# Performance work log

Hardware: AMD Instinct MI355X
Metric: run time of the kernel (lower is better)

## Reference

```python
import math
import jax, jax.numpy as jnp
from jax import lax

D_MODEL = 2048
BATCH = 1
SEQ = 8192
DEPTH = 4
DEC_BATCH = 4
DEC_SEQ = 2048

HEAD_DIM = 128
NA_HEADS = D_MODEL // HEAD_DIM
NA_WIN_ROWS = 8
NA_WIN_COLS = 16
GRID_W = 64
DIL_CONFIGS = ((128, 1), (512, 4), (2048, 16))
NB_GROUPS = len(DIL_CONFIGS)
NB_HEADS = D_MODEL // HEAD_DIM
T5_BUCKETS = 32
T5_MAX_DIST = 1024
X_HEADS = 4
N_MEM = 256
D_FF = 4 * D_MODEL
N_A_LAYERS = (DEPTH + 1) // 2
N_B_LAYERS = DEPTH // 2
RMS_EPS = 1e-6
NEG_INF = -1e30
ATTN_SCALE = 1.0 / math.sqrt(HEAD_DIM)


def rmsnorm(x, g):
    x32 = x.astype(jnp.float32)
    y = x32 * lax.rsqrt(jnp.mean(x32 * x32, axis=-1, keepdims=True) + RMS_EPS)
    return (y * g.astype(jnp.float32)).astype(x.dtype)


def t5_bucket(rel):
    nb = T5_BUCKETS // 2
    max_exact = nb // 2
    ret = jnp.where(rel > 0, nb, 0)
    n = jnp.abs(rel)
    n_f = jnp.maximum(n, 1).astype(jnp.float32)
    large = max_exact + (jnp.log(n_f / max_exact) / math.log(T5_MAX_DIST / max_exact)
                         * (nb - max_exact)).astype(jnp.int32)
    large = jnp.minimum(large, nb - 1)
    return ret + jnp.where(n < max_exact, n, large)


def neighborhood_mixer(h, w_qkv, qn, kn, rpb, w_o):
    bn, s, _ = h.shape
    rows = s // GRID_W
    kh = min(NA_WIN_ROWS, rows)
    qkv = (h @ w_qkv).reshape(bn, s, 3, NA_HEADS, HEAD_DIM)
    q = rmsnorm(qkv[:, :, 0], qn)
    k = rmsnorm(qkv[:, :, 1], kn)
    v = qkv[:, :, 2]
    r = jnp.arange(rows)
    rs = jnp.clip(r - kh // 2, 0, rows - kh)
    key_rows = rs[:, None] + jnp.arange(kh)[None, :]
    c = jnp.arange(GRID_W)
    cs = jnp.clip(c - NA_WIN_COLS // 2, 0, GRID_W - NA_WIN_COLS)
    col_ok = (c[None, :] >= cs[:, None]) & (c[None, :] < cs[:, None] + NA_WIN_COLS)
    qg = q.reshape(bn, rows, GRID_W, NA_HEADS, HEAD_DIM)
    kg = k.reshape(bn, rows, GRID_W, NA_HEADS, HEAD_DIM)[:, key_rows].reshape(bn, rows, kh * GRID_W, NA_HEADS, HEAD_DIM)
    vg = v.reshape(bn, rows, GRID_W, NA_HEADS, HEAD_DIM)[:, key_rows].reshape(bn, rows, kh * GRID_W, NA_HEADS, HEAD_DIM)
    logits = jnp.einsum('brqhd,brkhd->brhqk', qg, kg).astype(jnp.float32) * ATTN_SCALE
    dr = key_rows - r[:, None] + (NA_WIN_ROWS - 1)
    dc = jnp.clip(c[None, :] - c[:, None], -(NA_WIN_COLS - 1), NA_WIN_COLS - 1) + (NA_WIN_COLS - 1)
    bias = rpb[:, dr][..., dc]
    bias = bias.transpose(1, 0, 3, 2, 4).reshape(rows, NA_HEADS, GRID_W, kh * GRID_W)
    mask = jnp.tile(col_ok, (1, kh))
    logits = jnp.where(mask, logits + bias.astype(jnp.float32)[None], NEG_INF)
    p = jax.nn.softmax(logits, axis=-1).astype(v.dtype)
    o = jnp.einsum('brhqk,brkhd->brqhd', p, vg).reshape(bn, s, NA_HEADS * HEAD_DIM)
    return o @ w_o


def dilated_group_attn(q, k, v, t5_g, dil, radius):
    bn, s, nh, dh = q.shape
    L = s // dil
    n = bn * dil

    def to_res(t):
        return t.reshape(bn, L, dil, nh, dh).transpose(0, 2, 1, 3, 4).reshape(n, L, nh, dh)

    q, k, v = to_res(q), to_res(k), to_res(v)
    blk = radius
    nb = -(-L // blk)
    lp = nb * blk
    qp = jnp.pad(q, ((0, 0), (0, lp - L), (0, 0), (0, 0))).reshape(n, nb, blk, nh, dh)

    def windows(t):
        tp = jnp.pad(t, ((0, 0), (radius, lp - L + radius), (0, 0), (0, 0))).reshape(n, nb + 2, blk, nh, dh)
        return jnp.concatenate([tp[:, :nb], tp[:, 1:nb + 1], tp[:, 2:nb + 2]], axis=2)

    kw, vw = windows(k), windows(v)
    i = jnp.arange(blk)
    j = jnp.arange(3 * blk)
    dm = j[None, :] - blk - i[:, None]
    key_idx = jnp.arange(nb)[:, None] * blk - radius + j[None, :]
    valid = (jnp.abs(dm) <= radius)[None] & ((key_idx >= 0) & (key_idx < L))[:, None, :]
    bias = t5_g[t5_bucket(dm * dil)].transpose(2, 0, 1).astype(jnp.float32)
    logits = jnp.einsum('nbqhd,nbkhd->nbhqk', qp, kw).astype(jnp.float32) * ATTN_SCALE + bias[None, None]
    logits = jnp.where(valid[None, :, None], logits, NEG_INF)
    m = jnp.max(logits, axis=-1, keepdims=True)
    p = jnp.exp(logits - m)
    den = jnp.sum(p, axis=-1, keepdims=True)
    o = jnp.einsum('nbhqk,nbkhd->nbqhd', (p / den).astype(v.dtype), vw)
    lse = (m + jnp.log(den))[..., 0].transpose(0, 1, 3, 2)
    o = o.reshape(n, lp, nh, dh)[:, :L]
    lse = lse.reshape(n, lp, nh)[:, :L]
    o = o.reshape(bn, dil, L, nh, dh).transpose(0, 2, 1, 3, 4).reshape(bn, s, nh, dh)
    lse = lse.reshape(bn, dil, L, nh).transpose(0, 2, 1, 3).reshape(bn, s, nh)
    return o, lse


def dilated_mixer(h, w_qkv, qn, kn, t5_table, w_o):
    bn, s, _ = h.shape
    qkv = (h @ w_qkv).reshape(bn, s, NB_GROUPS, 3, NB_HEADS, HEAD_DIM)
    outs, lses = [], []
    for g, (window, dil) in enumerate(DIL_CONFIGS):
        q = rmsnorm(qkv[:, :, g, 0], qn[g])
        k = rmsnorm(qkv[:, :, g, 1], kn[g])
        v = qkv[:, :, g, 2]
        o, lse = dilated_group_attn(q, k, v, t5_table[:, g], dil, window // (2 * dil))
        outs.append(o)
        lses.append(lse)
    wts = jax.nn.softmax(jnp.stack(lses, axis=0), axis=0)
    o = jnp.sum(wts[..., None].astype(outs[0].dtype) * jnp.stack(outs, axis=0), axis=0)
    return o.reshape(bn, s, NB_HEADS * HEAD_DIM) @ w_o


def memory_cross_attn(h, mem_n, w_q, w_kv, qn, kn, w_o):
    bn, s, _ = h.shape
    nm = mem_n.shape[1]
    q = rmsnorm((h @ w_q).reshape(bn, s, X_HEADS, HEAD_DIM), qn)
    kv = (mem_n @ w_kv).reshape(bn, nm, 2, X_HEADS, HEAD_DIM)
    k = rmsnorm(kv[:, :, 0], kn)
    v = kv[:, :, 1]
    logits = jnp.einsum('bshd,bmhd->bhsm', q, k).astype(jnp.float32) * ATTN_SCALE
    p = jax.nn.softmax(logits, axis=-1).astype(v.dtype)
    o = jnp.einsum('bhsm,bmhd->bshd', p, v).reshape(bn, s, X_HEADS * HEAD_DIM)
    return o @ w_o


def sqrelu_mlp(h, w_up, w_down):
    a = jax.nn.relu(h @ w_up)
    return (a * a) @ w_down


def trunk(x, mem, g_mix, g_cross, g_mem, g_mlp, w_qkv_a, q_norm_a, k_norm_a, rpb_a, w_o_a,
          w_qkv_b, q_norm_b, k_norm_b, t5_table, w_o_b, w_q_x, w_kv_x, q_norm_x, k_norm_x, w_o_x,
          w_up, w_down):
    for i in range(DEPTH):
        h = rmsnorm(x, g_mix[i])
        li = i // 2
        if i % 2 == 0:
            x = x + neighborhood_mixer(h, w_qkv_a[li], q_norm_a[li], k_norm_a[li], rpb_a[li], w_o_a[li])
        else:
            x = x + dilated_mixer(h, w_qkv_b[li], q_norm_b[li], k_norm_b[li], t5_table, w_o_b[li])
        h = rmsnorm(x, g_cross[i])
        m = rmsnorm(mem, g_mem[i])
        x = x + memory_cross_attn(h, m, w_q_x[i], w_kv_x[i], q_norm_x[i], k_norm_x[i], w_o_x[i])
        h = rmsnorm(x, g_mlp[i])
        x = x + sqrelu_mlp(h, w_up[i], w_down[i])
    return x


def setup_inputs(seed: int = 0) -> dict:
    key = jax.random.key(seed)
    ks = jax.random.split(key, 32)

    def nrm(k, shape, scale):
        return jax.random.normal(k, shape, jnp.float32) * scale

    def gain(k, shape):
        return 1.0 + nrm(k, shape, 0.05)

    d = D_MODEL
    return {
        "x_prompt": nrm(ks[0], (BATCH, SEQ, d), 1.0),
        "x_sample": nrm(ks[1], (DEC_BATCH, DEC_SEQ, d), 1.0),
        "mem_prompt": nrm(ks[2], (BATCH, N_MEM, d), 1.0),
        "mem_sample": nrm(ks[3], (DEC_BATCH, N_MEM, d), 1.0),
        "g_mix": gain(ks[4], (DEPTH, d)),
        "g_cross": gain(ks[5], (DEPTH, d)),
        "g_mem": gain(ks[6], (DEPTH, d)),
        "g_mlp": gain(ks[7], (DEPTH, d)),
        "w_qkv_a": nrm(ks[8], (N_A_LAYERS, d, 3 * NA_HEADS * HEAD_DIM), d ** -0.5),
        "q_norm_a": gain(ks[9], (N_A_LAYERS, HEAD_DIM)),
        "k_norm_a": gain(ks[10], (N_A_LAYERS, HEAD_DIM)),
        "rpb_a": nrm(ks[11], (N_A_LAYERS, NA_HEADS, 2 * NA_WIN_ROWS - 1, 2 * NA_WIN_COLS - 1), 0.1),
        "w_o_a": nrm(ks[12], (N_A_LAYERS, NA_HEADS * HEAD_DIM, d), (NA_HEADS * HEAD_DIM) ** -0.5),
        "w_qkv_b": nrm(ks[13], (N_B_LAYERS, d, NB_GROUPS * 3 * NB_HEADS * HEAD_DIM), d ** -0.5),
        "q_norm_b": gain(ks[14], (N_B_LAYERS, NB_GROUPS, HEAD_DIM)),
        "k_norm_b": gain(ks[15], (N_B_LAYERS, NB_GROUPS, HEAD_DIM)),
        "t5_table": nrm(ks[16], (T5_BUCKETS, NB_GROUPS, NB_HEADS), 0.1),
        "w_o_b": nrm(ks[17], (N_B_LAYERS, NB_HEADS * HEAD_DIM, d), (NB_HEADS * HEAD_DIM) ** -0.5),
        "w_q_x": nrm(ks[18], (DEPTH, d, X_HEADS * HEAD_DIM), d ** -0.5),
        "w_kv_x": nrm(ks[19], (DEPTH, d, 2 * X_HEADS * HEAD_DIM), d ** -0.5),
        "q_norm_x": gain(ks[20], (DEPTH, HEAD_DIM)),
        "k_norm_x": gain(ks[21], (DEPTH, HEAD_DIM)),
        "w_o_x": nrm(ks[22], (DEPTH, X_HEADS * HEAD_DIM, d), (X_HEADS * HEAD_DIM) ** -0.5),
        "w_up": nrm(ks[23], (DEPTH, d, D_FF), d ** -0.5),
        "w_down": nrm(ks[24], (DEPTH, D_FF, d), D_FF ** -0.5),
    }


def reference(x_prompt, x_sample, mem_prompt, mem_sample, g_mix, g_cross, g_mem, g_mlp,
              w_qkv_a, q_norm_a, k_norm_a, rpb_a, w_o_a, w_qkv_b, q_norm_b, k_norm_b, t5_table, w_o_b,
              w_q_x, w_kv_x, q_norm_x, k_norm_x, w_o_x, w_up, w_down):
    y_prompt = trunk(x_prompt, mem_prompt, g_mix, g_cross, g_mem, g_mlp, w_qkv_a, q_norm_a, k_norm_a,
                     rpb_a, w_o_a, w_qkv_b, q_norm_b, k_norm_b, t5_table, w_o_b, w_q_x, w_kv_x,
                     q_norm_x, k_norm_x, w_o_x, w_up, w_down)
    y_sample = trunk(x_sample, mem_sample, g_mix, g_cross, g_mem, g_mlp, w_qkv_a, q_norm_a, k_norm_a,
                     rpb_a, w_o_a, w_qkv_b, q_norm_b, k_norm_b, t5_table, w_o_b, w_q_x, w_kv_x,
                     q_norm_x, k_norm_x, w_o_x, w_up, w_down)
    return (y_prompt, y_sample)
```

## Files before the change

### kernel.hip

```cpp
#include <hip/hip_runtime.h>
#include <cstdio>
#include <cstdint>
namespace pg8 {
#define PG8_LAS __attribute__((address_space(3)))
typedef unsigned short bf16_t;
typedef short bf16x8 __attribute__((ext_vector_type(8)));
typedef float f32x4 __attribute__((ext_vector_type(4)));
typedef unsigned u32x4 __attribute__((ext_vector_type(4)));
constexpr int BM = 256, BK = 64, HALF = 128, HTB = HALF * BK * 2  , STAGE_BYTES = 8 * HTB, NXCD = 8, WGM = 4;

__host__ __device__ __forceinline__ int lds_byte(int r, int c) { const int st = (r >> 4) * 2 + (c >> 5), rr = r & 15, cc = c & 31, ob = rr * 64 + cc * 2; return st * 1024 + (ob ^ (((ob >> 9) & 1) << 5)); }
__host__ __device__ __forceinline__ void stage_rc(int b, int& R, int& C) { const int st = b / 1024, sb = b % 1024, swz = sb ^ (((sb >> 9) & 1) << 5); R = (st >> 1) * 16 + swz / 64; C = (st & 1) * 32 + (swz % 64) / 2; }
__host__ __device__ __forceinline__ int perm32(int rho) { const int n = rho >> 4, i = rho & 15; return 8 * (i >> 2) + 4 * n + (i & 3); }

struct Unit { int pm, pn, ko; };
struct Gemm { const bf16_t* A; const bf16_t* Bt; int M, N, K, ld; };

struct StaticOrder {
    int nM, nN, nwg, G, c, wgm;
    __host__ __device__ void init(int M, int N, int G_, int c_, int wgm_ = WGM) { nM = M / BM; nN = N / BM; nwg = nM * nN; G = G_; c = c_; wgm = wgm_; }
    __host__ __device__ bool next(int i, Unit& u) const {
        const long L = (long)i * G + c; if (L >= nwg) return false;
        int wgid = (int)L; { const int q = nwg / NXCD, r = nwg % NXCD, xcd = wgid % NXCD, off = wgid / NXCD; wgid = (xcd < r ? xcd * (q + 1) : r * (q + 1) + (xcd - r) * q) + off; }
        const int nig = wgm * nN, gid = wgid / nig, fm = gid * wgm, gsz = (nM - fm) < wgm ? (nM - fm) : wgm;
// ... 508 lines not shown
        for (int c = 0; c < NC; ++c) {
            const int nj = (P::NCAND - 64 * c) < 64 ? (P::NCAND - 64 * c) : 64;
            for (int jj = 0; jj < nj; ++jj) {
                const int ktok = __shfl(kt[c], jj); const float pj = __shfl(sc[c], jj) * inv;
                const unsigned vw = *(const GAS unsigned*)(p.V + (size_t)ktok * p.ld + h * HD + 2 * lane);
                o0 += pj * bflo(vw); o1 += pj * bfhi(vw);
            }
        }
        *(GAS unsigned*)(p.O + (size_t)m * p.ldo + h * HD + 2 * lane) = pk2(o0, o1);
        if (p.lse != nullptr && lane == 0) p.lse[(size_t)m * 16 + h] = mx + __logf(l);
    }
}

namespace at {
using bf16x8 = __attribute__((ext_vector_type(8))) short;
using s16x4  = __attribute__((ext_vector_type(4))) short;
using f32x16 = __attribute__((ext_vector_type(16))) float;
using u32x4  = __attribute__((ext_vector_type(4))) unsigned;
#define KSWZ(row, colB) ((row) * 256 + ((colB) ^ (((row) & 7) << 4)))
#define SBAR() __builtin_amdgcn_sched_barrier(0)
constexpr int SHM_V = 16384, SHM_K = 16384;
constexpr int A_V = 0, A_K = 2 * SHM_V, A_OST = 65536;
constexpr int A_WS = LDSCTL_OFF + 1024, A_GQ = A_WS + 8 * 256, A_TB = A_GQ + 512, A_TB0 = A_TB + 256;
static_assert(A_TB0 + 4 * 640 <= LDS_BYTES, "attention LDS map");
constexpr float NEGM = -1e30f;
__device__ __forceinline__ int crow(int r, int hi) { return (r & 3) + 8 * (r >> 2) + 4 * hi; }
__device__ __forceinline__ unsigned cvtpk(float lo, float hi) { unsigned r; asm volatile("v_cvt_pk_bf16_f32 %0, %1, %2" : "=v"(r) : "v"(lo), "v"(hi)); return r; }
__device__ __forceinline__ float pl32_max(float v) { auto rr = __builtin_amdgcn_permlane32_swap(__float_as_uint(v), __float_as_uint(v), false, false); return fmaxf(__uint_as_float(rr[0]), __uint_as_float(rr[1])); }
__device__ __forceinline__ float pl32_sum(float v) { auto rr = __builtin_amdgcn_permlane32_swap(__float_as_uint(v), __float_as_uint(v), false, false); return __uint_as_float(rr[0]) + __uint_as_float(rr[1]); }
__device__ __forceinline__ int v_st(int k, int c) { const int kk = (k & ~0xC) | ((k & 4) << 1) | ((k & 8) >> 1); return ((kk >> 3) * 4 + (c >> 5)) * 512 + ((kk & 7) * 32 + (c & 31)) * 2; }
__device__ __forceinline__ int v_rd_base(int lane) { return ((lane & 3) << 3) | (((lane >> 2) & 3) << 6) | (((lane >> 4) & 1) << 5) | (((lane >> 5) & 1) << 8); }
constexpr int v_rd_off(int d0, int ks, int half) { return d0 * 512 + ks * 4096 + half * 2048; }
template <int OFF> __device__ __forceinline__ s16x4 tr_read(int vb) { s16x4 r; asm volatile("ds_read_b64_tr_b16 %0, %1 offset:%2" : "=&v"(r) : "v"(vb), "i"(OFF) : "memory"); return r; }
template <int D0> __device__ __forceinline__ void pv_one(f32x16& od, int vb, bf16x8 pa0, bf16x8 pa1, bf16x8 pa2, bf16x8 pa3) {
  const s16x4 l0 = tr_read<v_rd_off(D0, 0, 0)>(vb), h0 = tr_read<v_rd_off(D0, 0, 1)>(vb), l1 = tr_read<v_rd_off(D0, 1, 0)>(vb), h1 = tr_read<v_rd_off(D0, 1, 1)>(vb);
  const s16x4 l2 = tr_read<v_rd_off(D0, 2, 0)>(vb), h2 = tr_read<v_rd_off(D0, 2, 1)>(vb), l3 = tr_read<v_rd_off(D0, 3, 0)>(vb), h3 = tr_read<v_rd_off(D0, 3, 1)>(vb);
  asm volatile("s_waitcnt lgkmcnt(0)" ::: "memory"); SBAR();
#define PK(L, H) (bf16x8){L[0], L[1], L[2], L[3], H[0], H[1], H[2], H[3]}
  od = __builtin_amdgcn_mfma_f32_32x32x16_bf16(pa0, PK(l0, h0), od, 0, 0, 0);
  od = __builtin_amdgcn_mfma_f32_32x32x16_bf16(pa1, PK(l1, h1), od, 0, 0, 0);
  od = __builtin_amdgcn_mfma_f32_32x32x16_bf16(pa2, PK(l2, h2), od, 0, 0, 0);
  od = __builtin_amdgcn_mfma_f32_32x32x16_bf16(pa3, PK(l3, h3), od, 0, 0, 0);
#undef PK
}
__device__ __forceinline__ void qkt(f32x16& p0, f32x16& p1, const LAS unsigned char* Ks, const bf16x8 (&qf)[8], int r32, int hi) {
  bf16x8 kb0[2], kb1[2]; int kx[4];
#pragma unroll
  for (int k = 0; k < 4; ++k) kx[k] = KSWZ(r32, (k * 16 + hi * 8) * 2);
#define QKT_LOAD(d0_, s_) do { const LAS unsigned char* kp_ = Ks + kx[(d0_) & 3] + ((d0_) >> 2) * 128; kb0[s_] = *(const LAS bf16x8*)kp_; kb1[s_] = *(const LAS bf16x8*)(kp_ + 8192); } while (0)
  QKT_LOAD(0, 0); QKT_LOAD(1, 1);
  SBAR();
#pragma unroll
  for (int d0 = 0; d0 < 8; ++d0) { const int sl = d0 & 1;
    p0 = __builtin_amdgcn_mfma_f32_32x32x16_bf16(kb0[sl], qf[d0], p0, 0, 0, 0); p1 = __builtin_amdgcn_mfma_f32_32x32x16_bf16(kb1[sl], qf[d0], p1, 0, 0, 0);
    SBAR();
    if (d0 + 2 < 8) { QKT_LOAD(d0 + 2, sl); SBAR(); } }
#undef QKT_LOAD
}
template <int CTRL> __device__ __forceinline__ float dppf(float v) { return __builtin_bit_cast(float, __builtin_amdgcn_update_dpp(0, __builtin_bit_cast(int, v), CTRL, 0xf, 0xf, true)); }
__device__ __forceinline__ float row16_sum(float v) { v += dppf<0xB1>(v); v += dppf<0x4E>(v); v += dppf<0x141>(v); v += dppf<0x140>(v); return v; }
__device__ __forceinline__ u32x4 knorm(u32x4 w, float epsv) {
  float f[8]; float ss = 0.f;
#pragma unroll
  for (int e = 0; e < 4; ++e) { f[2 * e] = bflo(w[e]); f[2 * e + 1] = bfhi(w[e]); ss += f[2 * e] * f[2 * e] + f[2 * e + 1] * f[2 * e + 1]; }
  ss = row16_sum(ss);
  const float rs = __builtin_amdgcn_rsqf(ss * (1.f / HD) + epsv);
  u32x4 o;
#pragma unroll
  for (int e = 0; e < 4; ++e) o[e] = cvtpk(f[2 * e] * rs, f[2 * e + 1] * rs);
  return o;
}
__device__ __forceinline__ float u64f(u64 v) { return (float)(unsigned)(v >> 32) * 4294967296.f + (float)(unsigned)v; }
__device__ __forceinline__ u32x4 vscale(u32x4 w, float sc) {
  u32x4 o;
#pragma unroll
  for (int e = 0; e < 4; ++e) o[e] = cvtpk(bflo(w[e]) * sc, bfhi(w[e]) * sc);
  return o;
}

struct PolNA {
  static constexpr bool HAS_BIAS = true, HAS_LSE = false, KV_RS = false, KV_PRE = true, Q_PRE = true, Q_PARTS2 = false, MASK_IN_TABLE = false; static constexpr int LDQ = NQKV, LDK = NQKV, LDO = DM, NUNITS = 1024, TB_LO = 0, TB_HI = 465;
  const bf16* Q; const bf16* K; const bf16* V; bf16* O; float* lse; const u64* ss; const float* qn; const float* kn; const float* rpb;
  int h, sb, r0, rows, kr0, T;
  __device__ __forceinline__ static int rs_of(int r, int rows) { int x = r - 4; return x < 0 ? 0 : (x > rows - 8 ? rows - 8 : x); }
  __device__ __forceinline__ void decode(int u) { h = u & 15; const int blk = u >> 4;
    if (blk < 32) { sb = 0; rows = 128; r0 = 4 * blk; } else { sb = S_P + ((blk - 32) >> 3) * S_S; rows = 32; r0 = 4 * ((blk - 32) & 7); }
    kr0 = rs_of(r0, rows); T = rs_of(r0 + 3, rows) + 8 - kr0; }
  __device__ __forceinline__ int qbase(int p) const { return sb + (r0 + p) * 64; }
  __device__ __forceinline__ int kbase(int t) const { return sb + (kr0 + t) * 64; }
  __device__ __forceinline__ int stride() const { return 1; }
  __device__ __forceinline__ bool first_group() const { return true; }
  __device__ __forceinline__ size_t q2off() const { return 0; }
  __device__ __forceinline__ bool active(int p, int t) const { const int rel = kr0 + t - rs_of(r0 + p, rows); return rel >= 0 && rel <= 7; }
  __device__ __forceinline__ void bias_params(int p, int t, int i, int& tboff, int& lo, int& hi_) const { tboff = (kr0 + t - (r0 + p) + 7) * 31 + 15; int cs = i - 8; cs = cs < 0 ? 0 : (cs > 48 ? 48 : cs); lo = cs - i; hi_ = lo + 15; }
  __device__ __forceinline__ int tb_pre(int x) const { return x < 465 ? x : 464; }
  __device__ __forceinline__ float tb_req(int i) const { return rpb[h * 465 + i]; }
  __device__ __forceinline__ float tb_fin(int, float v) const { return v * LOG2E; }
};
struct PolDil {
  static constexpr bool HAS_BIAS = true, HAS_LSE = true, KV_RS = false, KV_PRE = true, Q_PRE = true, Q_PARTS2 = false, MASK_IN_TABLE = true; static constexpr int LDQ = NQKV, LDK = NQKV, LDO = DM, NUNITS = 1024, TB_LO = -64, TB_HI = 192;
  const bf16* Q; const bf16* K; const bf16* V; bf16* O; float* lse; const u64* ss; const float* qn; const float* kn; const float* t5; int g, dil;
  int h, sb, rho, nb0, kbfirst, T; bool caseB;
  __device__ __forceinline__ void decode(int u) { h = u & 15; const int chunk = u >> 4; int len, c;
    if (chunk < 32) { sb = 0; len = S_P; c = chunk; } else { sb = S_P + ((chunk - 32) >> 3) * S_S; len = S_S; c = (chunk - 32) & 7; }
    const int nblk = (len / dil) >> 6;
    if (nblk >= 4) { caseB = false; const int per = nblk >> 2; rho = c / per; nb0 = 4 * (c - rho * per); kbfirst = nb0 > 0 ? nb0 - 1 : 0; const int kblast = (nb0 + 4 < nblk) ? nb0 + 4 : nblk - 1; T = kblast - kbfirst + 1; }
    else { caseB = true; rho = 2 * c; nb0 = 0; kbfirst = 0; T = 4; } }
  __device__ __forceinline__ int qbase(int p) const { return caseB ? sb + (p & 1) * 64 * dil + rho + (p >> 1) : sb + (nb0 + p) * 64 * dil + rho; }
  __device__ __forceinline__ int kbase(int t) const { return caseB ? sb + (t & 1) * 64 * dil + rho + (t >> 1) : sb + (kbfirst + t) * 64 * dil + rho; }
  __device__ __forceinline__ int stride() const { return dil; }
  __device__ __forceinline__ bool first_group() const { return g == 0; }
  __device__ __forceinline__ size_t q2off() const { return 0; }
  __device__ __forceinline__ int delta(int p, int t) const { return caseB ? ((t >> 1) - (p >> 1)) * 1024 + (t & 1) - (p & 1) : kbfirst + t - (nb0 + p); }
  __device__ __forceinline__ bool active(int p, int t) const { const int d = delta(p, t); return d >= -1 && d <= 1; }
  __device__ __forceinline__ void bias_params(int p, int t, int i, int& tboff, int& lo, int& hi_) const { const int d = delta(p, t); tboff = 64 + 64 * d; lo = -64 - 64 * d; hi_ = 64 - 64 * d; }
  __device__ __forceinline__ int tb_pre(int x) const { return (int)T5B[g][(x >= 0 && x <= 128) ? x : 0] * 48 + g * 16; }
  __device__ __forceinline__ float tb_req(int i) const { return t5[i + h]; }
  __device__ __forceinline__ float tb_fin(int x, float v) const { return (x >= 0 && x <= 128) ? v * LOG2E : NEGM; }
};
struct PolX {
  static constexpr bool HAS_BIAS = false, HAS_LSE = false, KV_RS = false, KV_PRE = false, Q_PRE = false, Q_PARTS2 = true, MASK_IN_TABLE = false; static constexpr int LDQ = 512, LDK = 1024, LDO = 512, NUNITS = 256, TB_LO = 0, TB_HI = 0;
  const bf16* Q; const bf16* K; const bf16* V; bf16* O; float* lse; const u64* ss; const float* qn; const float* kn;
  int h, q0, mb, T;
  __device__ __forceinline__ void decode(int u) { h = u & 3; q0 = (u >> 2) * 256; mb = q0 < S_P ? 0 : 1 + ((q0 - S_P) >> 11); T = 4; }
  __device__ __forceinline__ int qbase(int p) const { return q0 + p * 64; }
  __device__ __forceinline__ int kbase(int t) const { return mb * NMEM + t * 64; }
  __device__ __forceinline__ int stride() const { return 1; }
  __device__ __forceinline__ bool first_group() const { return true; }
  __device__ __forceinline__ size_t q2off() const { return (size_t)(WS_XQ2 - WS_XQ) / 2; }
  __device__ __forceinline__ bool active(int, int) const { return true; }
  __device__ __forceinline__ void bias_params(int, int, int, int& tboff, int& lo, int& hi_) const { tboff = 0; lo = 0; hi_ = 0; }
  __device__ __forceinline__ int tb_pre(int) const { return 0; }
  __device__ __forceinline__ float tb_req(int) const { return 0.f; }
  __device__ __forceinline__ float tb_fin(int, float) const { return 0.f; }
};

template <class P> __device__ __forceinline__ void attn_phase(P pol, LAS unsigned char* L, int G) {
  int tid_l = threadIdx.x; asm volatile("" : "+v"(tid_l));
  const int tid = tid_l, lane = tid & 63, r32 = lane & 31, hi = lane >> 5; const int wid = __builtin_amdgcn_readfirstlane(tid >> 6);
  const int pr = wid >> 1, qi = 32 * (wid & 1) + r32;
  LAS unsigned char* const Vl = L + A_V; LAS unsigned char* const Kl = L + A_K;
  LAS float* const wsf = (LAS float*)(L + A_WS) + wid * 64; LAS float* const gq = (LAS float*)(L + A_GQ); LAS float* const tb = (LAS float*)(L + A_TB0);
  LAS unsigned char* const ost = L + A_OST + wid * 8192;
  const int sr = tid >> 4, sc = (tid & 15) * 8, vst0 = v_st(sr, sc), vst1 = vst0 + 8192, kst0 = KSWZ(sr, sc * 2), kst1 = kst0 + 8192;
  const int vb0 = (int)(unsigned)(uintptr_t)Vl + v_rd_base(lane);
  if (!P::Q_PRE && tid < HD) gq[tid] = pol.qn[tid] * pol.kn[tid] * (ATTN_SCALE * LOG2E);
  __syncthreads();
  static_assert(P::TB_HI - P::TB_LO <= NWAVES * 64, "one bias table entry per thread");
  const int tbi = P::HAS_BIAS ? pol.tb_pre(P::TB_LO + tid) : 0; (void)tbi;
  for (int u = blockIdx.x; u < P::NUNITS; u += G) {
    pol.decode(u);
    const int T = pol.T, hoff = pol.h * HD;
    const int qb = __builtin_amdgcn_readfirstlane(pol.qbase(pr)), strd = pol.stride();
    u32x4 ks0, ks1, vs0, vs1; u64 rs0 = 0, rs1 = 0;
    const unsigned so0 = (unsigned)(sr * strd * P::LDK + hoff + sc), so1 = so0 + (unsigned)(32 * strd * P::LDK);
#define SLOAD(t) do { const size_t tb_ = (size_t)__builtin_amdgcn_readfirstlane(pol.kbase(t)) * P::LDK; const bf16* Kt_ = pol.K + tb_; const bf16* Vt_ = pol.V + tb_; \
      ks0 = *(const GAS u32x4*)(Kt_ + so0); ks1 = *(const GAS u32x4*)(Kt_ + so1); vs0 = *(const GAS u32x4*)(Vt_ + so0); vs1 = *(const GAS u32x4*)(Vt_ + so1); \
      if (P::KV_RS) { const u64* sp_ = pol.ss + __builtin_amdgcn_readfirstlane(pol.kbase(t)); rs0 = sp_[sr * strd]; rs1 = sp_[(32 + sr) * strd]; } } while (0)
#define SWRITE(b) do { float e0_ = RMS_EPS, e1_ = RMS_EPS; \
      if (P::KV_RS) { const float v0_ = u64f(rs0) * SS_INV + RMS_EPS, v1_ = u64f(rs1) * SS_INV + RMS_EPS; e0_ = RMS_EPS * v0_; e1_ = RMS_EPS * v1_; \
        vs0 = vscale(vs0, __builtin_amdgcn_rsqf(v0_)); vs1 = vscale(vs1, __builtin_amdgcn_rsqf(v1_)); } \
      *(LAS u32x4*)(Vl + (b) * SHM_V + vst0) = vs0; *(LAS u32x4*)(Vl + (b) * SHM_V + vst1) = vs1; \
      *(LAS u32x4*)(Kl + (b) * SHM_K + kst0) = P::KV_PRE ? ks0 : knorm(ks0, e0_); *(LAS u32x4*)(Kl + (b) * SHM_K + kst1) = P::KV_PRE ? ks1 : knorm(ks1, e1_); } while (0)
    SLOAD(0);
    const float tbv = P::HAS_BIAS ? pol.tb_req(tbi) : 0.f;
    bf16x8 qf[8];
    if (P::Q_PRE) {
      const bf16* Qp = pol.Q + (size_t)qb * P::LDQ + (unsigned)(qi * strd * P::LDQ + hoff + hi * 8);
#pragma unroll
      for (int d0 = 0; d0 < 8; ++d0) qf[d0] = __builtin_bit_cast(bf16x8, *(const GAS u32x4*)(Qp + d0 * 16));
    } else { const bf16* Qp = pol.Q + (size_t)qb * P::LDQ + (unsigned)(qi * strd * P::LDQ + hoff + hi * 8);
      const u64 ssq = pol.ss[qb + qi * strd];
      u32x4 qw[8]; float ss = 0.f;
#pragma unroll
      for (int d0 = 0; d0 < 8; ++d0) qw[d0] = *(const GAS u32x4*)(Qp + d0 * 16);
      if (P::Q_PARTS2) {
#pragma unroll
        for (int d0 = 0; d0 < 8; ++d0) { const u32x4 q2 = *(const GAS u32x4*)(Qp + pol.q2off() + d0 * 16);
#pragma unroll
          for (int e = 0; e < 4; ++e) qw[d0][e] = cvtpk(bflo(qw[d0][e]) + bflo(q2[e]), bfhi(qw[d0][e]) + bfhi(q2[e])); } }
      const float varq = u64f(ssq) * SS_INV + RMS_EPS;
#pragma unroll
      for (int d0 = 0; d0 < 8; ++d0)
#pragma unroll
        for (int e = 0; e < 4; ++e) { const float a = bflo(qw[d0][e]), b = bfhi(qw[d0][e]); ss += a * a + b * b; }
      ss = pl32_sum(ss);
      const float rq = __builtin_amdgcn_rsqf(ss * (1.f / HD) + RMS_EPS * varq);
#pragma unroll
      for (int d0 = 0; d0 < 8; ++d0) { const f32x4 g0 = *(const LAS f32x4*)(gq + d0 * 16 + hi * 8), g1 = *(const LAS f32x4*)(gq + d0 * 16 + hi * 8 + 4); u32x4 w;
        w[0] = cvtpk(bflo(qw[d0][0]) * rq * g0[0], bfhi(qw[d0][0]) * rq * g0[1]); w[1] = cvtpk(bflo(qw[d0][1]) * rq * g0[2], bfhi(qw[d0][1]) * rq * g0[3]);
        w[2] = cvtpk(bflo(qw[d0][2]) * rq * g1[0], bfhi(qw[d0][2]) * rq * g1[1]); w[3] = cvtpk(bflo(qw[d0][3]) * rq * g1[2], bfhi(qw[d0][3]) * rq * g1[3]);
        qf[d0] = __builtin_bit_cast(bf16x8, w); } }
    if (P::HAS_BIAS) { const int x = P::TB_LO + tid; if (x < P::TB_HI) tb[x] = pol.tb_fin(x, tbv); }
    SWRITE(0);
    __syncthreads();
    constexpr float m_reg = 0.f; float l_reg = 0.f; f32x16 o[4] = {};
#define PK4(Pv, BASE, OUT) do { unsigned a0 = cvtpk(Pv[BASE + 0], Pv[BASE + 1]), a1 = cvtpk(Pv[BASE + 2], Pv[BASE + 3]);   \
    unsigned b0_ = cvtpk(Pv[BASE + 4], Pv[BASE + 5]), b1_ = cvtpk(Pv[BASE + 6], Pv[BASE + 7]);                              \
    auto r0_ = __builtin_amdgcn_permlane32_swap(a0, b0_, false, false); auto r1_ = __builtin_amdgcn_permlane32_swap(a1, b1_, false, false); \
    u32x4 w_ = {r0_[0], r1_[0], r0_[1], r1_[1]}; OUT = __builtin_bit_cast(bf16x8, w_); } while (0)
#define PIN8(a) asm volatile("" : "+v"(a[0]), "+v"(a[1]), "+v"(a[2]), "+v"(a[3]), "+v"(a[4]), "+v"(a[5]), "+v"(a[6]), "+v"(a[7]))
    for (int t = 0; t < T; ++t) {
      const int b = t & 1;
      if (t + 1 < T) SLOAD(t + 1);
      if (pol.active(pr, t)) {
        f32x16 p0 = {}, p1 = {};
        int tboff = 0, lo = 0, hi_ = 0; if (P::HAS_BIAS) pol.bias_params(pr, t, qi, tboff, lo, hi_);
        if (P::HAS_BIAS) {
          const LAS unsigned char* tbp = (const LAS unsigned char*)tb + 4 * (tboff + 4 * hi - qi);
#pragma unroll
          for (int rr = 0; rr < 16; ++rr) { const int cj = (rr & 3) + 8 * (rr >> 2); p0[rr] = *(const LAS float*)(tbp + 4 * cj); p1[rr] = *(const LAS float*)(tbp + 4 * (cj + 32)); }
        }
        qkt(p0, p1, Kl + b * SHM_K, qf, r32, hi);
        if (P::HAS_BIAS && !P::MASK_IN_TABLE) {
          const int dbase = 4 * hi - qi - lo; const unsigned width = (unsigned)(hi_ - lo);
#pragma unroll
          for (int rr = 0; rr < 16; ++rr) { const int cj = (rr & 3) + 8 * (rr >> 2);
            p0[rr] = ((unsigned)(dbase + cj) <= width) ? p0[rr] : NEGM; p1[rr] = ((unsigned)(dbase + cj + 32) <= width) ? p1[rr] : NEGM; }
        }
        float ps = 0.f;
#pragma unroll
        for (int r = 0; r < 16; ++r) { p0[r] = __builtin_amdgcn_exp2f(p0[r]); p1[r] = __builtin_amdgcn_exp2f(p1[r]); ps += p0[r] + p1[r]; }
        ps = pl32_sum(ps);
        l_reg += ps;
        bf16x8 pa0, pa1, pa2, pa3;
        PK4(p0, 0, pa0); PK4(p0, 8, pa1); PK4(p1, 0, pa2); PK4(p1, 8, pa3);
        SBAR();
        const int vb = vb0 + b * SHM_V;
        pv_one<0>(o[0], vb, pa0, pa1, pa2, pa3); pv_one<1>(o[1], vb, pa0, pa1, pa2, pa3); pv_one<2>(o[2], vb, pa0, pa1, pa2, pa3); pv_one<3>(o[3], vb, pa0, pa1, pa2, pa3);
      }
      if (t + 1 < T) SWRITE(b ^ 1);
      __syncthreads();
    }
#undef PK4
#undef PIN8
    if (hi == 0) wsf[32 + r32] = l_reg;
    asm volatile("s_waitcnt lgkmcnt(0)" ::: "memory");
#pragma unroll
    for (int r = 0; r < 16; ++r) { const int orow = crow(r, hi); const float rl = __builtin_amdgcn_rcpf(wsf[32 + orow]);
#pragma unroll
      for (int d0 = 0; d0 < 4; ++d0) *(LAS unsigned short*)(ost + (orow * 128 + d0 * 32 + r32) * 2) = (unsigned short)f2bf(o[d0][r] * rl); }
    asm volatile("s_waitcnt lgkmcnt(0)" ::: "memory");
    if (P::HAS_LSE) {
      const bool first = pol.first_group();
      float lse_n = (m_reg + __builtin_amdgcn_logf(l_reg)) * 0.6931471805599453f;
      if (!first) { if (hi == 0) { float* lp = pol.lse + (size_t)(qb + qi * strd) * 16 + pol.h; const float lse_p = *lp; const float Lm = fmaxf(lse_p, lse_n);
          const float wp = __expf(lse_p - Lm), wn = __expf(lse_n - Lm), sm = wp + wn, inv = 1.0f / sm; wsf[r32] = wp * inv; wsf[32 + r32] = wn * inv; *lp = Lm + __logf(sm); }
        asm volatile("s_waitcnt lgkmcnt(0)" ::: "memory"); }
      else { if (hi == 0) pol.lse[(size_t)(qb + qi * strd) * 16 + pol.h] = lse_n; }
#pragma unroll
      for (int it = 0; it < 8; ++it) { const int row = it * 4 + (lane >> 4), ch = lane & 15;
        u32x4 v = *(const LAS u32x4*)(ost + row * 256 + ch * 16);
        bf16* gp = pol.O + (size_t)qb * P::LDO + (unsigned)((32 * (wid & 1) + row) * strd * P::LDO + hoff + ch * 8);
        if (!first) { const u32x4 pv_ = *(const GAS u32x4*)gp; const float wp = wsf[row], wn = wsf[32 + row];
#pragma unroll
          for (int e = 0; e < 4; ++e) v[e] = cvtpk(bflo(pv_[e]) * wp + bflo(v[e]) * wn, bfhi(pv_[e]) * wp + bfhi(v[e]) * wn); }
        *(GAS u32x4*)gp = v; }
    } else {
#pragma unroll
      for (int it = 0; it < 8; ++it) { const int row = it * 4 + (lane >> 4), ch = lane & 15;
        const u32x4 v = *(const LAS u32x4*)(ost + row * 256 + ch * 16);
        *(GAS u32x4*)(pol.O + (size_t)qb * P::LDO + (unsigned)((32 * (wid & 1) + row) * strd * P::LDO + hoff + ch * 8)) = v; }
// ... 93 lines not shown
        transpose_tensor(ka->in[22], nullptr, 0, 4, XHEAD * HD, DM, WSB(WS_WOX), scr, gw, NGW, lane);
        transpose_tensor(ka->in[23], ka->in[7], DM, 4, DM, DFF, WSB(WS_WUP), scr, gw, NGW, lane);
        transpose_tensor(ka->in[24], nullptr, 0, 4, DFF, DM, WSB(WS_WDN), scr, gw, NGW, lane);
        const float* mem_prompt = ka->in[2]; const float* mem_sample = ka->in[3]; const float* g_mem = ka->in[6]; bf16* MEMN = WSB(WS_OG);
        for (int t = gw; t < 4 * MEMROWS; t += NGW) { const int i = t / MEMROWS, r = t - i * MEMROWS;
            const float* mr = r < NMEM ? mem_prompt + (size_t)r * DM : mem_sample + (size_t)(r - NMEM) * DM;
            rms_row_to_bf16(mr, g_mem + i * DM, MEMN + (size_t)t * DM, lane); }
        { const float* x0 = ka->in[0]; const float* x1 = ka->in[1]; bf16* XB = WSB(WS_H); u64* SS = (u64*)(ws + WS_SS);
          for (int m = gw; m < MTOK; m += NGW) row_to_bf16_ss(m < S_P ? x0 + (size_t)m * DM : x1 + (size_t)(m - S_P) * DM, XB + (size_t)m * DM, SS + m, lane);
          for (int i = blockIdx.x * (NWAVES * 64) + tid; i < 2 * MTOK; i += G * NWAVES * 64) SS[MTOK + i] = 0ull; }
        }
        __syncthreads();
    PH_END
    for (int layer = 0; layer < 4; ++layer) {
        const int li = layer >> 1; const bool odd = (layer & 1) != 0;
        const int ngroups = odd ? 3 : 1;
        for (int step = 0; step <= ngroups; ++step) {
            PH_BEGIN
                if (step > 0) {
                    const int grp = step - 1; bf16* QKV = WSB((grp & 1) ? WS_OG : WS_QKV);
                    if (!odd) {
                        at::PolNA P{}; P.Q = QKV; P.K = QKV + DM; P.V = QKV + 2 * DM; P.O = WSB(WS_O); P.lse = nullptr; P.ss = (const u64*)(ws + WS_SS); P.qn = ka->in[9] + li * HD; P.kn = ka->in[10] + li * HD; P.rpb = ka->in[11] + (size_t)li * 16 * 15 * 31;
                        for (int rep_ = 0; rep_ < R_ATT_NA; ++rep_) at::attn_phase<at::PolNA>(P, L, G);
                    } else { const int dil = grp == 0 ? 1 : (grp == 1 ? 4 : 16);
                        at::PolDil P{}; P.Q = QKV; P.K = QKV + DM; P.V = QKV + 2 * DM; P.O = WSB(WS_O); P.lse = (float*)(ws + WS_LSE);
                        P.ss = (const u64*)(ws + WS_SS); P.qn = ka->in[14] + (li * 3 + grp) * HD; P.kn = ka->in[15] + (li * 3 + grp) * HD; P.t5 = ka->in[16]; P.g = grp; P.dil = dil;
                        for (int rep_ = 0; rep_ < R_ATT_DIL; ++rep_) at::attn_phase<at::PolDil>(P, L, G);
                    }
                }
                if (step < ngroups) {
                    const int grp = step;
                    if (layer > 0 && grp == 0) { u64* SS = (u64*)(ws + WS_SS); for (int i = blockIdx.x * (NWAVES * 64) + tid; i < MTOK; i += G * NWAVES * 64) SS[2 * MTOK + i] = 0ull; }
                    const bf16* Bt = odd ? WSB(WS_WQKVB) + ((size_t)li * 3 + grp) * NQKV * DM : WSB(WS_WQKVA) + (size_t)li * NQKV * DM;
                    pg8::Gemm g{WSB(WS_H), Bt, MTOK, NQKV, DM}; pg8::StaticOrder S; S.init(MTOK, NQKV, G, (int)blockIdx.x, WGM_QKV);
                    LAS float* varl = (LAS float*)(L + LDSCTL_OFF + 1024); LAS float* red = (LAS float*)(L + LDSCTL_OFF + 4096); LAS float* gql = (LAS float*)(L + LDSCTL_OFF + 3072);
                    pg8::Unit u0, u3; const int pm0 = S.next(0, u0) ? u0.pm : -1, pm1 = S.next(3, u3) ? u3.pm : -1;
                    __syncthreads();
                    { const int pmx = tid < 256 ? pm0 : pm1; if (pmx >= 0) varl[tid] = at::u64f(((const u64*)(ws + WS_SS))[pmx * 256 + (tid & 255)]) * SS_INV + RMS_EPS; }
                    if (tid < HD) { const float* qn_ = odd ? ka->in[14] + (li * 3 + grp) * HD : ka->in[9] + li * HD; const float* kn_ = odd ? ka->in[15] + (li * 3 + grp) * HD : ka->in[10] + li * HD;
                        gql[tid] = qn_[tid] * kn_[tid] * (ATTN_SCALE * LOG2E); }
                    __syncthreads();
                    pg8::EpiQKV E{WSB((grp & 1) ? WS_OG : WS_QKV), NQKV, varl, red, pm0, pm1, (const u64*)(ws + WS_SS), gql};
                    for (int rep_ = 0; rep_ < R_GQ; ++rep_) pg8::gemm_phase<pg8::EpiQKV, pg8::StaticOrder, true, true>(L + RING_OFF, g, S, E);
                }
            PH_END
        }
        PH_BEGIN
            float* X = ka->out;
            pg8::Gemm g{WSB(WS_O), (odd ? WSB(WS_WOB) : WSB(WS_WOA)) + (size_t)li * DM * DM, MTOK, DM, DM}; pg8::StaticOrder S; S.init(MTOK, DM, G, (int)blockIdx.x, WGM_RES);
            u64* SS = (u64*)(ws + WS_SS);
            for (int i = blockIdx.x * (NWAVES * 64) + tid; i < MTOK; i += G * NWAVES * 64) SS[i] = 0ull;
            pg8::EpiRes E{WSB(WS_H), nullptr, DM, SS + MTOK, nullptr};
            for (int rep_ = 1; rep_ < R_GR; ++rep_) { pg8::EpiRes E2 = E; E2.outf = (float*)(ws + 960 * MiB); E2.ssout = (u64*)(ws + 8 * MiB); pg8::gemm_phase<pg8::EpiRes, pg8::StaticOrder, true, true>(L + RING_OFF, g, S, E2); }
            pg8::gemm_phase<pg8::EpiRes, pg8::StaticOrder, true, true>(L + RING_OFF, g, S, E);
        PH_END
        PH_BEGIN
            const int nkv = (layer == 0 && G > 160) ? 80 : 0;
            pg8::Gemm g{WSB(WS_H), WSB(WS_WQX) + (size_t)layer * 512 * DM, MTOK, 512, DM / 2, DM}; QxOrder S{G - nkv, (int)blockIdx.x - nkv};
            pg8::EpiBf16<0> E{WSB(WS_XQ), 512, 0, 0, (size_t)(WS_XQ2 - WS_XQ) / 2};
            for (int rep_ = 0; rep_ < R_GU; ++rep_) pg8::gemm_phase<pg8::EpiBf16<0>, QxOrder, true, true>(L + RING_OFF, g, S, E);
            if (layer == 0) {
                pg8::Gemm g2{WSB(WS_OG), WSB(WS_WKVX), 4 * MEMROWS, 4 * 1024, DM}; KvOrder S2{G, (int)blockIdx.x};
                pg8::EpiBf16<0> E2{WSB(WS_KVM), 1024, 1024, 0};
                pg8::gemm_phase<pg8::EpiBf16<0>, KvOrder, true, true>(L + RING_OFF, g2, S2, E2);
            }
        PH_END
        PH_BEGIN
// ... 60 lines not shown
```

Before: 8.718 ms.

## Skip dead MFMA blocks in attention via per-tile liveness classes; stage Q in LDS

Attention tiles are now dispatched to compile-time specialised bodies by a liveness class. For neighbourhood attention, whole halves of the score tile are known masked depending on wave parity. For dilated attention, edge tiles are masked on one side. The specialised bodies skip the QK^T MFMAs, bias loads, exp2, packing and PV MFMAs/LDS reads for those sub-blocks. Q fragments are moved from registers into per-wave LDS staging, read back inside qkt to cut register pressure, at the cost of extra LDS traffic. A scalar-register hint on blockIdx is also added to the QKV GEMM setup.

```diff
diff --git a/kernel.hip b/kernel.hip
--- a/kernel.hip
+++ b/kernel.hip
@@ -564,27 +564,30 @@
 __device__ __forceinline__ int v_rd_base(int lane) { return ((lane & 3) << 3) | (((lane >> 2) & 3) << 6) | (((lane >> 4) & 1) << 5) | (((lane >> 5) & 1) << 8); }
 constexpr int v_rd_off(int d0, int ks, int half) { return d0 * 512 + ks * 4096 + half * 2048; }
 template <int OFF> __device__ __forceinline__ s16x4 tr_read(int vb) { s16x4 r; asm volatile("ds_read_b64_tr_b16 %0, %1 offset:%2" : "=&v"(r) : "v"(vb), "i"(OFF) : "memory"); return r; }
-template <int D0> __device__ __forceinline__ void pv_one(f32x16& od, int vb, bf16x8 pa0, bf16x8 pa1, bf16x8 pa2, bf16x8 pa3) {
-  const s16x4 l0 = tr_read<v_rd_off(D0, 0, 0)>(vb), h0 = tr_read<v_rd_off(D0, 0, 1)>(vb), l1 = tr_read<v_rd_off(D0, 1, 0)>(vb), h1 = tr_read<v_rd_off(D0, 1, 1)>(vb);
-  const s16x4 l2 = tr_read<v_rd_off(D0, 2, 0)>(vb), h2 = tr_read<v_rd_off(D0, 2, 1)>(vb), l3 = tr_read<v_rd_off(D0, 3, 0)>(vb), h3 = tr_read<v_rd_off(D0, 3, 1)>(vb);
+template <int D0, int SKIP = 0> __device__ __forceinline__ void pv_one(f32x16& od, int vb, bf16x8 pa0, bf16x8 pa1, bf16x8 pa2, bf16x8 pa3) {
+  s16x4 l0 = {}, h0 = {}, l1 = {}, h1 = {}, l2 = {}, h2 = {}, l3 = {}, h3 = {};
+  if (!(SKIP & 1)) { l0 = tr_read<v_rd_off(D0, 0, 0)>(vb); h0 = tr_read<v_rd_off(D0, 0, 1)>(vb); }
+  if (!(SKIP & 2)) { l1 = tr_read<v_rd_off(D0, 1, 0)>(vb); h1 = tr_read<v_rd_off(D0, 1, 1)>(vb); }
+  if (!(SKIP & 4)) { l2 = tr_read<v_rd_off(D0, 2, 0)>(vb); h2 = tr_read<v_rd_off(D0, 2, 1)>(vb); }
+  if (!(SKIP & 8)) { l3 = tr_read<v_rd_off(D0, 3, 0)>(vb); h3 = tr_read<v_rd_off(D0, 3, 1)>(vb); }
   asm volatile("s_waitcnt lgkmcnt(0)" ::: "memory"); SBAR();
 #define PK(L, H) (bf16x8){L[0], L[1], L[2], L[3], H[0], H[1], H[2], H[3]}
-  od = __builtin_amdgcn_mfma_f32_32x32x16_bf16(pa0, PK(l0, h0), od, 0, 0, 0);
-  od = __builtin_amdgcn_mfma_f32_32x32x16_bf16(pa1, PK(l1, h1), od, 0, 0, 0);
-  od = __builtin_amdgcn_mfma_f32_32x32x16_bf16(pa2, PK(l2, h2), od, 0, 0, 0);
-  od = __builtin_amdgcn_mfma_f32_32x32x16_bf16(pa3, PK(l3, h3), od, 0, 0, 0);
+  if (!(SKIP & 1)) od = __builtin_amdgcn_mfma_f32_32x32x16_bf16(pa0, PK(l0, h0), od, 0, 0, 0);
+  if (!(SKIP & 2)) od = __builtin_amdgcn_mfma_f32_32x32x16_bf16(pa1, PK(l1, h1), od, 0, 0, 0);
+  if (!(SKIP & 4)) od = __builtin_amdgcn_mfma_f32_32x32x16_bf16(pa2, PK(l2, h2), od, 0, 0, 0);
+  if (!(SKIP & 8)) od = __builtin_amdgcn_mfma_f32_32x32x16_bf16(pa3, PK(l3, h3), od, 0, 0, 0);
 #undef PK
 }
-__device__ __forceinline__ void qkt(f32x16& p0, f32x16& p1, const LAS unsigned char* Ks, const bf16x8 (&qf)[8], int r32, int hi) {
-  bf16x8 kb0[2], kb1[2]; int kx[4];
-#pragma unroll
-  for (int k = 0; k < 4; ++k) kx[k] = KSWZ(r32, (k * 16 + hi * 8) * 2);
-#define QKT_LOAD(d0_, s_) do { const LAS unsigned char* kp_ = Ks + kx[(d0_) & 3] + ((d0_) >> 2) * 128; kb0[s_] = *(const LAS bf16x8*)kp_; kb1[s_] = *(const LAS bf16x8*)(kp_ + 8192); } while (0)
+template <int V> struct IC { static constexpr int value = V; };
+template <bool NB0 = true, bool NB1 = true> __device__ __forceinline__ void qkt(f32x16& p0, f32x16& p1, const LAS unsigned char* Ks, const LAS unsigned char* qst, const int (&kx)[4]) {
+  bf16x8 kb0[2] = {}, kb1[2] = {}, qq[2];
+#define QKT_LOAD(d0_, s_) do { const LAS unsigned char* kp_ = Ks + kx[(d0_) & 3] + ((d0_) >> 2) * 128; if (NB0) kb0[s_] = *(const LAS bf16x8*)kp_; if (NB1) kb1[s_] = *(const LAS bf16x8*)(kp_ + 8192); qq[s_] = *(const LAS bf16x8*)(qst + (d0_) * 1024); } while (0)
   QKT_LOAD(0, 0); QKT_LOAD(1, 1);
   SBAR();
 #pragma unroll
   for (int d0 = 0; d0 < 8; ++d0) { const int sl = d0 & 1;
-    p0 = __builtin_amdgcn_mfma_f32_32x32x16_bf16(kb0[sl], qf[d0], p0, 0, 0, 0); p1 = __builtin_amdgcn_mfma_f32_32x32x16_bf16(kb1[sl], qf[d0], p1, 0, 0, 0);
+    if (NB0) p0 = __builtin_amdgcn_mfma_f32_32x32x16_bf16(kb0[sl], qq[sl], p0, 0, 0, 0);
+    if (NB1) p1 = __builtin_amdgcn_mfma_f32_32x32x16_bf16(kb1[sl], qq[sl], p1, 0, 0, 0);
     SBAR();
     if (d0 + 2 < 8) { QKT_LOAD(d0 + 2, sl); SBAR(); } }
 #undef QKT_LOAD
@@ -611,7 +614,7 @@
 }
 
 struct PolNA {
-  static constexpr bool HAS_BIAS = true, HAS_LSE = false, KV_RS = false, KV_PRE = true, Q_PRE = true, Q_PARTS2 = false, MASK_IN_TABLE = false; static constexpr int LDQ = NQKV, LDK = NQKV, LDO = DM, NUNITS = 1024, TB_LO = 0, TB_HI = 465;
+  static constexpr bool HAS_BIAS = true, HAS_LSE = false, KV_RS = false, KV_PRE = true, Q_PRE = true, Q_PARTS2 = false, MASK_IN_TABLE = false; static constexpr int LVSET = 1; static constexpr int LDQ = NQKV, LDK = NQKV, LDO = DM, NUNITS = 1024, TB_LO = 0, TB_HI = 465;
   const bf16* Q; const bf16* K; const bf16* V; bf16* O; float* lse; const u64* ss; const float* qn; const float* kn; const float* rpb;
   int h, sb, r0, rows, kr0, T;
   __device__ __forceinline__ static int rs_of(int r, int rows) { int x = r - 4; return x < 0 ? 0 : (x > rows - 8 ? rows - 8 : x); }
@@ -628,9 +631,10 @@
   __device__ __forceinline__ int tb_pre(int x) const { return x < 465 ? x : 464; }
   __device__ __forceinline__ float tb_req(int i) const { return rpb[h * 465 + i]; }
   __device__ __forceinline__ float tb_fin(int, float v) const { return v * LOG2E; }
+  __device__ __forceinline__ int live_class(int, int, int odd) const { return odd ? 2 : 1; }
 };
 struct PolDil {
-  static constexpr bool HAS_BIAS = true, HAS_LSE = true, KV_RS = false, KV_PRE = true, Q_PRE = true, Q_PARTS2 = false, MASK_IN_TABLE = true; static constexpr int LDQ = NQKV, LDK = NQKV, LDO = DM, NUNITS = 1024, TB_LO = -64, TB_HI = 192;
+  static constexpr bool HAS_BIAS = true, HAS_LSE = true, KV_RS = false, KV_PRE = true, Q_PRE = true, Q_PARTS2 = false, MASK_IN_TABLE = true; static constexpr int LVSET = 2; static constexpr int LDQ = NQKV, LDK = NQKV, LDO = DM, NUNITS = 1024, TB_LO = -64, TB_HI = 192;
   const bf16* Q; const bf16* K; const bf16* V; bf16* O; float* lse; const u64* ss; const float* qn; const float* kn; const float* t5; int g, dil;
   int h, sb, rho, nb0, kbfirst, T; bool caseB;
   __device__ __forceinline__ void decode(int u) { h = u & 15; const int chunk = u >> 4; int len, c;
@@ -649,9 +653,10 @@
   __device__ __forceinline__ int tb_pre(int x) const { return (int)T5B[g][(x >= 0 && x <= 128) ? x : 0] * 48 + g * 16; }
   __device__ __forceinline__ float tb_req(int i) const { return t5[i + h]; }
   __device__ __forceinline__ float tb_fin(int x, float v) const { return (x >= 0 && x <= 128) ? v * LOG2E : NEGM; }
+  __device__ __forceinline__ int live_class(int p, int t, int odd) const { const int d = delta(p, t); return (odd && d == -1) ? 3 : ((!odd && d == 1) ? 4 : 0); }
 };
 struct PolX {
-  static constexpr bool HAS_BIAS = false, HAS_LSE = false, KV_RS = false, KV_PRE = false, Q_PRE = false, Q_PARTS2 = true, MASK_IN_TABLE = false; static constexpr int LDQ = 512, LDK = 1024, LDO = 512, NUNITS = 256, TB_LO = 0, TB_HI = 0;
+  static constexpr bool HAS_BIAS = false, HAS_LSE = false, KV_RS = false, KV_PRE = false, Q_PRE = false, Q_PARTS2 = true, MASK_IN_TABLE = false; static constexpr int LVSET = 0; static constexpr int LDQ = 512, LDK = 1024, LDO = 512, NUNITS = 256, TB_LO = 0, TB_HI = 0;
   const bf16* Q; const bf16* K; const bf16* V; bf16* O; float* lse; const u64* ss; const float* qn; const float* kn;
   int h, q0, mb, T;
   __device__ __forceinline__ void decode(int u) { h = u & 3; q0 = (u >> 2) * 256; mb = q0 < S_P ? 0 : 1 + ((q0 - S_P) >> 11); T = 4; }
@@ -665,6 +670,7 @@
   __device__ __forceinline__ int tb_pre(int) const { return 0; }
   __device__ __forceinline__ float tb_req(int) const { return 0.f; }
   __device__ __forceinline__ float tb_fin(int, float) const { return 0.f; }
+  __device__ __forceinline__ int live_class(int, int, int) const { return 0; }
 };
 
 template <class P> __device__ __forceinline__ void attn_phase(P pol, LAS unsigned char* L, int G) {
@@ -676,6 +682,9 @@
   LAS unsigned char* const ost = L + A_OST + wid * 8192;
   const int sr = tid >> 4, sc = (tid & 15) * 8, vst0 = v_st(sr, sc), vst1 = vst0 + 8192, kst0 = KSWZ(sr, sc * 2), kst1 = kst0 + 8192;
   const int vb0 = (int)(unsigned)(uintptr_t)Vl + v_rd_base(lane);
+  int kx[4];
+#pragma unroll
+  for (int k = 0; k < 4; ++k) kx[k] = KSWZ(r32, (k * 16 + hi * 8) * 2);
   if (!P::Q_PRE && tid < HD) gq[tid] = pol.qn[tid] * pol.kn[tid] * (ATTN_SCALE * LOG2E);
   __syncthreads();
   static_assert(P::TB_HI - P::TB_LO <= NWAVES * 64, "one bias table entry per thread");
@@ -723,6 +732,9 @@
         w[0] = cvtpk(bflo(qw[d0][0]) * rq * g0[0], bfhi(qw[d0][0]) * rq * g0[1]); w[1] = cvtpk(bflo(qw[d0][1]) * rq * g0[2], bfhi(qw[d0][1]) * rq * g0[3]);
         w[2] = cvtpk(bflo(qw[d0][2]) * rq * g1[0], bfhi(qw[d0][2]) * rq * g1[1]); w[3] = cvtpk(bflo(qw[d0][3]) * rq * g1[2], bfhi(qw[d0][3]) * rq * g1[3]);
         qf[d0] = __builtin_bit_cast(bf16x8, w); } }
+    const LAS unsigned char* const qst = ost + lane * 16;
+#pragma unroll
+    for (int d0 = 0; d0 < 8; ++d0) *(LAS bf16x8*)(ost + d0 * 1024 + lane * 16) = qf[d0];
     if (P::HAS_BIAS) { const int x = P::TB_LO + tid; if (x < P::TB_HI) tb[x] = pol.tb_fin(x, tbv); }
     SWRITE(0);
     __syncthreads();
@@ -736,30 +748,47 @@
       const int b = t & 1;
       if (t + 1 < T) SLOAD(t + 1);
       if (pol.active(pr, t)) {
-        f32x16 p0 = {}, p1 = {};
-        int tboff = 0, lo = 0, hi_ = 0; if (P::HAS_BIAS) pol.bias_params(pr, t, qi, tboff, lo, hi_);
-        if (P::HAS_BIAS) {
-          const LAS unsigned char* tbp = (const LAS unsigned char*)tb + 4 * (tboff + 4 * hi - qi);
-#pragma unroll
-          for (int rr = 0; rr < 16; ++rr) { const int cj = (rr & 3) + 8 * (rr >> 2); p0[rr] = *(const LAS float*)(tbp + 4 * cj); p1[rr] = *(const LAS float*)(tbp + 4 * (cj + 32)); }
-        }
-        qkt(p0, p1, Kl + b * SHM_K, qf, r32, hi);
-        if (P::HAS_BIAS && !P::MASK_IN_TABLE) {
-          const int dbase = 4 * hi - qi - lo; const unsigned width = (unsigned)(hi_ - lo);
-#pragma unroll
-          for (int rr = 0; rr < 16; ++rr) { const int cj = (rr & 3) + 8 * (rr >> 2);
-            p0[rr] = ((unsigned)(dbase + cj) <= width) ? p0[rr] : NEGM; p1[rr] = ((unsigned)(dbase + cj + 32) <= width) ? p1[rr] : NEGM; }
-        }
-        float ps = 0.f;
-#pragma unroll
-        for (int r = 0; r < 16; ++r) { p0[r] = __builtin_amdgcn_exp2f(p0[r]); p1[r] = __builtin_amdgcn_exp2f(p1[r]); ps += p0[r] + p1[r]; }
-        ps = pl32_sum(ps);
-        l_reg += ps;
-        bf16x8 pa0, pa1, pa2, pa3;
-        PK4(p0, 0, pa0); PK4(p0, 8, pa1); PK4(p1, 0, pa2); PK4(p1, 8, pa3);
-        SBAR();
-        const int vb = vb0 + b * SHM_V;
-        pv_one<0>(o[0], vb, pa0, pa1, pa2, pa3); pv_one<1>(o[1], vb, pa0, pa1, pa2, pa3); pv_one<2>(o[2], vb, pa0, pa1, pa2, pa3); pv_one<3>(o[3], vb, pa0, pa1, pa2, pa3);
+        auto body = [&](auto lvc) {
+          constexpr int LV = decltype(lvc)::value;
+          constexpr bool NB0 = LV != 3, NB1 = LV != 4;
+          auto live0 = [](int rr) constexpr { return LV == 3 ? false : (LV == 2 ? rr >= 12 : true); };
+          auto live1 = [](int rr) constexpr { return LV == 4 ? false : (LV == 1 ? rr < 4 : true); };
+          f32x16 p0 = {}, p1 = {};
+          int tboff = 0, lo = 0, hi_ = 0; if (P::HAS_BIAS) pol.bias_params(pr, t, qi, tboff, lo, hi_);
+          if (P::HAS_BIAS) {
+            const LAS unsigned char* tbp = (const LAS unsigned char*)tb + 4 * (tboff + 4 * hi - qi);
+#pragma unroll
+            for (int rr = 0; rr < 16; ++rr) { const int cj = (rr & 3) + 8 * (rr >> 2); if (live0(rr)) p0[rr] = *(const LAS float*)(tbp + 4 * cj); if (live1(rr)) p1[rr] = *(const LAS float*)(tbp + 4 * (cj + 32)); }
+          }
+          qkt<NB0, NB1>(p0, p1, Kl + b * SHM_K, qst, kx);
+          if (P::HAS_BIAS && !P::MASK_IN_TABLE) {
+            const int dbase = 4 * hi - qi - lo; const unsigned width = (unsigned)(hi_ - lo);
+#pragma unroll
+            for (int rr = 0; rr < 16; ++rr) { const int cj = (rr & 3) + 8 * (rr >> 2);
+              if (live0(rr)) p0[rr] = ((unsigned)(dbase + cj) <= width) ? p0[rr] : NEGM; if (live1(rr)) p1[rr] = ((unsigned)(dbase + cj + 32) <= width) ? p1[rr] : NEGM; }
+          }
+          float ps = 0.f;
+#pragma unroll
+          for (int r = 0; r < 16; ++r) { if (live0(r)) { p0[r] = __builtin_amdgcn_exp2f(p0[r]); ps += p0[r]; } if (live1(r)) { p1[r] = __builtin_amdgcn_exp2f(p1[r]); ps += p1[r]; } }
+          ps = pl32_sum(ps);
+          l_reg += ps;
+#define PKG(Pv, R0, LIVE) ((LIVE) ? cvtpk(Pv[R0], Pv[(R0) + 1]) : 0u)
+#define PK4L(Pv, BASE, LVF, OUT) do { unsigned a0 = PKG(Pv, BASE + 0, LVF(BASE + 0)), a1 = PKG(Pv, BASE + 2, LVF(BASE + 2)), b0_ = PKG(Pv, BASE + 4, LVF(BASE + 4)), b1_ = PKG(Pv, BASE + 6, LVF(BASE + 6)); \
+            auto r0_ = __builtin_amdgcn_permlane32_swap(a0, b0_, false, false); auto r1_ = __builtin_amdgcn_permlane32_swap(a1, b1_, false, false); \
+            u32x4 w_ = {r0_[0], r1_[0], r0_[1], r1_[1]}; OUT = __builtin_bit_cast(bf16x8, w_); } while (0)
+          bf16x8 pa0 = {}, pa1 = {}, pa2 = {}, pa3 = {};
+          constexpr int SK = (!live0(0) && !live0(4) ? 1 : 0) | (!live0(8) && !live0(12) ? 2 : 0) | (!live1(0) && !live1(4) ? 4 : 0) | (!live1(8) && !live1(12) ? 8 : 0);
+          if (!(SK & 1)) PK4L(p0, 0, live0, pa0); if (!(SK & 2)) PK4L(p0, 8, live0, pa1); if (!(SK & 4)) PK4L(p1, 0, live1, pa2); if (!(SK & 8)) PK4L(p1, 8, live1, pa3);
+#undef PK4L
+#undef PKG
+          SBAR();
+          const int vb = vb0 + b * SHM_V;
+          pv_one<0, SK>(o[0], vb, pa0, pa1, pa2, pa3); pv_one<1, SK>(o[1], vb, pa0, pa1, pa2, pa3); pv_one<2, SK>(o[2], vb, pa0, pa1, pa2, pa3); pv_one<3, SK>(o[3], vb, pa0, pa1, pa2, pa3);
+        };
+        const int lvcls = pol.live_class(pr, t, wid & 1);
+        if constexpr (P::LVSET == 1) { if (lvcls == 1) body(IC<1>{}); else body(IC<2>{}); }
+        else if constexpr (P::LVSET == 2) { if (lvcls == 3) body(IC<3>{}); else if (lvcls == 4) body(IC<4>{}); else body(IC<0>{}); }
+        else body(IC<0>{});
       }
       if (t + 1 < T) SWRITE(b ^ 1);
       __syncthreads();
@@ -919,7 +948,8 @@
                     const int grp = step;
                     if (layer > 0 && grp == 0) { u64* SS = (u64*)(ws + WS_SS); for (int i = blockIdx.x * (NWAVES * 64) + tid; i < MTOK; i += G * NWAVES * 64) SS[2 * MTOK + i] = 0ull; }
                     const bf16* Bt = odd ? WSB(WS_WQKVB) + ((size_t)li * 3 + grp) * NQKV * DM : WSB(WS_WQKVA) + (size_t)li * NQKV * DM;
-                    pg8::Gemm g{WSB(WS_H), Bt, MTOK, NQKV, DM}; pg8::StaticOrder S; S.init(MTOK, NQKV, G, (int)blockIdx.x, WGM_QKV);
+                    int bx_ = (int)blockIdx.x; asm volatile("" : "+s"(bx_));
+                    pg8::Gemm g{WSB(WS_H), Bt, MTOK, NQKV, DM}; pg8::StaticOrder S; S.init(MTOK, NQKV, G, bx_, WGM_QKV);
                     LAS float* varl = (LAS float*)(L + LDSCTL_OFF + 1024); LAS float* red = (LAS float*)(L + LDSCTL_OFF + 4096); LAS float* gql = (LAS float*)(L + LDSCTL_OFF + 3072);
                     pg8::Unit u0, u3; const int pm0 = S.next(0, u0) ? u0.pm : -1, pm1 = S.next(3, u3) ? u3.pm : -1;
                     __syncthreads();
```

Measured after the change: 8.696 ms. About the same (-0.3%).
